# Optimization experiments

Hardware: AMD Instinct MI355X
Metric: run time of the kernel (lower is better)

The kernel has to match this reference:

```python
import jax, jax.numpy as jnp
from jax import lax

D_MODEL = 1024
BATCH = 16
SEQ = 256
DEPTH = 2
DEC_BATCH = 2
DEC_SEQ = 2048

GRID_W = 64
N_EVEN = (DEPTH + 1) // 2
N_ODD = DEPTH // 2
N_DIR = 2
CONV_W = D_MODEL
CONV_TAPS = 3
WKV_W = D_MODEL
WKV_HEAD_DIM = 64
WKV_HEADS = WKV_W // WKV_HEAD_DIM
DECAY_RANK = 64
ICLR_RANK = 64
GN_EPS = 64e-5
GLA_HEADS = 4
GLA_DK_TOTAL = D_MODEL // 2
GLA_DV_TOTAL = D_MODEL
GLA_DK = GLA_DK_TOTAL // GLA_HEADS
GLA_DV = GLA_DV_TOTAL // GLA_HEADS
GLA_GATE_RANK = 16
GLA_GATE_NORM = 16.0
GLA_CHUNK = 64
EVEN_IN = 4 * CONV_W + 4 * WKV_W
ODD_IN = 2 * GLA_DK_TOTAL + 2 * GLA_DV_TOTAL
EVEN_SPLITS = [CONV_W, 2 * CONV_W, 3 * CONV_W, 4 * CONV_W, 4 * CONV_W + WKV_W, 4 * CONV_W + 2 * WKV_W, 4 * CONV_W + 3 * WKV_W]
ODD_SPLITS = [GLA_DK_TOTAL, 2 * GLA_DK_TOTAL, 2 * GLA_DK_TOTAL + GLA_DV_TOTAL]
NORM_EPS = 1e-6


def _rmsnorm(x, g):
    xf = x.astype(jnp.float32)
    y = xf * lax.rsqrt(jnp.mean(xf * xf, axis=-1, keepdims=True) + NORM_EPS)
    return (y * g.astype(jnp.float32)).astype(x.dtype)


def _short_conv(u, w, row_len):
    b, t, ch = u.shape
    ug = u.reshape(b, t // row_len, row_len, ch)
    up = jnp.pad(ug, ((0, 0), (0, 0), (1, 1), (0, 0)))
    y = w[0] * up[:, :, :-2] + w[1] * up[:, :, 1:-1] + w[2] * up[:, :, 2:]
    return y.reshape(b, t, ch)


def _orient(xf, xb):
    return jnp.stack([xf, jnp.flip(xb, axis=1)], axis=0)


def _unorient(o):
    return o[0] + jnp.flip(o[1], axis=1)


def _wkv7_scan(r, w, k, kk, a, v, s0):
    def step(s, inp):
        r_t, w_t, k_t, kk_t, a_t, v_t = inp
        s_kk = jnp.einsum('zbhvk,zbhk->zbhv', s, kk_t)
        s = (s * w_t[..., None, :] - s_kk[..., :, None] * (kk_t * a_t)[..., None, :]
             + v_t[..., :, None] * k_t[..., None, :])
        return s, jnp.einsum('zbhvk,zbhk->zbhv', s, r_t)
    xs = tuple(jnp.moveaxis(z, 2, 0) for z in (r, w, k, kk, a, v))
    s_fin, o = lax.scan(step, s0, xs)
    return jnp.moveaxis(o, 0, 2), s_fin


def _gla_chunk_scan(q, k, v, g, s0):
    z, b, t, h, _ = q.shape
    n = t // GLA_CHUNK

    def chunks(x):
        return x.reshape(z, b, n, GLA_CHUNK, h, x.shape[-1]).transpose(2, 0, 1, 4, 3, 5)

    mask = jnp.tril(jnp.ones((GLA_CHUNK, GLA_CHUNK), dtype=bool))

    def step(s, inp):
        q_c, k_c, v_c, g_c = inp
        bc = jnp.cumsum(g_c, axis=-2)
        b_last = bc[..., -1:, :]
        qe = q_c * jnp.exp(bc)
        ke = k_c * jnp.exp(-bc)
        att = jnp.where(mask, jnp.einsum('zbhid,zbhjd->zbhij', qe, ke), 0.0)
        o = jnp.einsum('zbhij,zbhje->zbhie', att, v_c) + jnp.einsum('zbhid,zbhde->zbhie', qe, s)
        s = (jnp.exp(b_last)[..., 0, :, None] * s
             + jnp.einsum('zbhjd,zbhje->zbhde', k_c * jnp.exp(b_last - bc), v_c))
        return s, o

    s_fin, o = lax.scan(step, s0, (chunks(q), chunks(k), chunks(v), chunks(g)))
    o = o.transpose(1, 2, 0, 4, 3, 5).reshape(z, b, t, h, v.shape[-1])
    return o, s_fin


def _mixer_conv_wkv(h, s0, row_len, w_in, w_out, conv_w, w0, w1, w2, a0, a1, a2,
                    k_k, k_a, r_k, ln_w, ln_b):
    f32 = jnp.float32
    b, t, _ = h.shape
    heads = lambda z: z.reshape(z.shape[:-1] + (WKV_HEADS, WKV_HEAD_DIM))
    u, gb, gc, zc, r, k, v, zw = jnp.split(h @ w_in, EVEN_SPLITS, axis=-1)
    o_conv = jax.nn.silu(zc) * gb * _short_conv(gc * u, conv_w, row_len)
    hf = h.astype(f32)
    w_raw = w0[:, None, None, :] + jnp.einsum('zbtr,zrc->zbtc', jnp.tanh(jnp.einsum('btd,zdr->zbtr', hf, w1)), w2)
    decay = jnp.exp(-jnp.exp(-jax.nn.softplus(-w_raw) - 0.5))
    iclr = jax.nn.sigmoid(a0[:, None, None, :] + jnp.einsum('zbtr,zrc->zbtc', jnp.einsum('btd,zdr->zbtr', hf, a1), a2))
    rf, kf, vf = r.astype(f32), k.astype(f32), v.astype(f32)
    kk = heads(kf * k_k)
    kk = kk / jnp.maximum(jnp.sqrt(jnp.sum(kk * kk, axis=-1, keepdims=True)), 1e-12)
    k_mod = heads(kf[None] * (1.0 + (iclr - 1.0) * k_a))
    decay_h, iclr_h = heads(decay), heads(iclr)
    rh, vh = heads(rf), heads(vf)
    o, s_fin = _wkv7_scan(_orient(rh, rh), _orient(decay_h[0], decay_h[1]), _orient(k_mod[0], k_mod[1]),
                          _orient(kk, kk), _orient(iclr_h[0], iclr_h[1]), _orient(vh, vh), s0.astype(f32))
    o = _unorient(o)
    mu = jnp.mean(o, axis=-1, keepdims=True)
    var = jnp.mean(jnp.square(o - mu), axis=-1, keepdims=True)
    gn = ((o - mu) * lax.rsqrt(var + GN_EPS)).reshape(b, t, WKV_W) * ln_w + ln_b
    bonus = jnp.sum(rh[None] * k_mod * r_k, axis=(0, -1))[..., None] * vh
    o_wkv = (gn + bonus.reshape(b, t, WKV_W)) * jax.nn.silu(zw.astype(f32))
    y = jnp.concatenate([o_conv, o_wkv.astype(h.dtype)], axis=-1) @ w_out
    return y, s_fin


def _mixer_gla(h, s0, w_in, w_out, gk1, gk2, gk_b, g_norm):
    f32 = jnp.float32
    b, t, _ = h.shape
    kh = lambda z: z.reshape(z.shape[:-1] + (GLA_HEADS, GLA_DK))
    vhd = lambda z: z.reshape(z.shape[:-1] + (GLA_HEADS, GLA_DV))
    q, k, v, zg = jnp.split(h @ w_in, ODD_SPLITS, axis=-1)
    hf = h.astype(f32)
    g = jax.nn.log_sigmoid(jnp.einsum('zbtr,zrc->zbtc', jnp.einsum('btd,zdr->zbtr', hf, gk1), gk2)
                           + gk_b[:, None, None, :]) / GLA_GATE_NORM
    g = kh(g)
    qh = kh(q.astype(f32) * GLA_DK ** -0.5)
    khh = kh(k.astype(f32))
    vh = vhd(v.astype(f32))
    o, s_fin = _gla_chunk_scan(_orient(qh, qh), _orient(khh, khh), _orient(vh, vh),
                               _orient(g[0], g[1]), s0.astype(f32))
    o = _unorient(o)
    o = o * lax.rsqrt(jnp.mean(o * o, axis=-1, keepdims=True) + NORM_EPS) * g_norm
    o = o.reshape(b, t, GLA_DV_TOTAL) * jax.nn.silu(zg.astype(f32))
    return o.astype(h.dtype) @ w_out, s_fin


def _trunk(x, cvec, s_wkv, s_gla, row_len, norm_g, ada_w, ada_b, final_g, even, odd):
    f32 = jnp.float32
    new_wkv, new_gla = [], []
    cf = jax.nn.silu(cvec.astype(f32))
    for l in range(DEPTH):
        mod = cf @ ada_w[l].astype(f32) + ada_b[l].astype(f32)
        shift, scale, gate = jnp.split(mod[:, None, :], 3, axis=-1)
        h = (_rmsnorm(x, norm_g[l]).astype(f32) * (1.0 + scale) + shift).astype(x.dtype)
        i = l // 2
        if l % 2 == 0:
            y, s = _mixer_conv_wkv(h, jnp.swapaxes(s_wkv[:, i], 0, 1), row_len, *[p[i] for p in even])
            new_wkv.append(jnp.swapaxes(s, 0, 1))
        else:
            y, s = _mixer_gla(h, jnp.swapaxes(s_gla[:, i], 0, 1), *[p[i] for p in odd])
            new_gla.append(jnp.swapaxes(s, 0, 1))
        x = (x.astype(f32) + gate * y.astype(f32)).astype(x.dtype)
    return _rmsnorm(x, final_g), jnp.stack(new_wkv, axis=1), jnp.stack(new_gla, axis=1)


def setup_inputs(seed: int = 0) -> dict:
    key = jax.random.key(seed)
    ks = iter(jax.random.split(key, 40))
    f32 = jnp.float32
    nrm = lambda shape, s: jax.random.normal(next(ks), shape, f32) * s
    D = D_MODEL
    return {
        'x_prompt': nrm((BATCH, SEQ, D), 1.0),
        'x_sample': nrm((DEC_BATCH, DEC_SEQ, D), 1.0),
        'state_wkv': nrm((DEC_BATCH, N_EVEN, N_DIR, WKV_HEADS, WKV_HEAD_DIM, WKV_HEAD_DIM), 0.3),
        'state_gla': nrm((DEC_BATCH, N_ODD, N_DIR, GLA_HEADS, GLA_DK, GLA_DV), 0.3),
        'c': nrm((DEC_BATCH, D), 1.0),
        'c_ctx': nrm((D,), 1.0),
        'norm_g': 1.0 + nrm((DEPTH, D), 0.02),
        'ada_w': nrm((DEPTH, D, 3 * D), 0.5 * D ** -0.5),
        'ada_b': nrm((DEPTH, 3 * D), 0.01),
        'final_g': 1.0 + nrm((D,), 0.02),
        'e_w_in': nrm((N_EVEN, D, EVEN_IN), D ** -0.5),
        'e_w_out': nrm((N_EVEN, CONV_W + WKV_W, D), (CONV_W + WKV_W) ** -0.5),
        'conv_w': nrm((N_EVEN, CONV_TAPS, CONV_W), 0.5),
        'wkv_w0': jax.random.uniform(next(ks), (N_EVEN, N_DIR, WKV_W), f32, -6.0, 1.0),
        'wkv_w1': nrm((N_EVEN, N_DIR, D, DECAY_RANK), D ** -0.5),
        'wkv_w2': nrm((N_EVEN, N_DIR, DECAY_RANK, WKV_W), 0.1 * DECAY_RANK ** -0.5),
        'wkv_a0': nrm((N_EVEN, N_DIR, WKV_W), 0.5),
        'wkv_a1': nrm((N_EVEN, N_DIR, D, ICLR_RANK), D ** -0.5),
        'wkv_a2': nrm((N_EVEN, N_DIR, ICLR_RANK, WKV_W), 0.1 * ICLR_RANK ** -0.5),
        'wkv_k_k': 0.85 + nrm((N_EVEN, WKV_W), 0.1),
        'wkv_k_a': 1.0 + nrm((N_EVEN, WKV_W), 0.1),
        'wkv_r_k': nrm((N_EVEN, WKV_HEADS, WKV_HEAD_DIM), 0.1),
        'wkv_ln_w': 1.0 + nrm((N_EVEN, WKV_W), 0.02),
        'wkv_ln_b': nrm((N_EVEN, WKV_W), 0.01),
        'o_w_in': nrm((N_ODD, D, ODD_IN), D ** -0.5),
        'o_w_out': nrm((N_ODD, GLA_DV_TOTAL, D), GLA_DV_TOTAL ** -0.5),
        'gla_gk1': nrm((N_ODD, N_DIR, D, GLA_GATE_RANK), D ** -0.5),
        'gla_gk2': nrm((N_ODD, N_DIR, GLA_GATE_RANK, GLA_DK_TOTAL), GLA_GATE_RANK ** -0.5),
        'gla_gk_b': nrm((N_ODD, N_DIR, GLA_DK_TOTAL), 0.5),
        'gla_g_norm': 1.0 + nrm((N_ODD, GLA_DV), 0.02),
    }


def reference(x_prompt, x_sample, state_wkv, state_gla, c, c_ctx, norm_g, ada_w, ada_b, final_g,
              e_w_in, e_w_out, conv_w, wkv_w0, wkv_w1, wkv_w2, wkv_a0, wkv_a1, wkv_a2,
              wkv_k_k, wkv_k_a, wkv_r_k, wkv_ln_w, wkv_ln_b,
              o_w_in, o_w_out, gla_gk1, gla_gk2, gla_gk_b, gla_g_norm):
    even = (e_w_in, e_w_out, conv_w, wkv_w0, wkv_w1, wkv_w2, wkv_a0, wkv_a1, wkv_a2,
            wkv_k_k, wkv_k_a, wkv_r_k, wkv_ln_w, wkv_ln_b)
    odd = (o_w_in, o_w_out, gla_gk1, gla_gk2, gla_gk_b, gla_g_norm)
    n_ctx_req, ctx_len = x_prompt.shape[0], x_prompt.shape[1]
    zero_wkv = jnp.zeros((n_ctx_req,) + state_wkv.shape[1:], jnp.float32)
    zero_gla = jnp.zeros((n_ctx_req,) + state_gla.shape[1:], jnp.float32)
    y_prompt, new_state_wkv, new_state_gla = _trunk(x_prompt, c_ctx[None, :], zero_wkv, zero_gla, ctx_len,
                                                    norm_g, ada_w, ada_b, final_g, even, odd)
    y_sample, _, _ = _trunk(x_sample, c, state_wkv, state_gla, GRID_W,
                            norm_g, ada_w, ada_b, final_g, even, odd)
    return (y_prompt, y_sample, new_state_wkv, new_state_gla)
```

## Files before the change

### kernel.hip

```cpp
#include <hip/hip_runtime.h>
#include <hip/hip_cooperative_groups.h>
#include <cstdio>
namespace cg = cooperative_groups;

#define LAS __attribute__((address_space(3)))
typedef unsigned short bf16_t;
typedef short bf16x8 __attribute__((ext_vector_type(8)));
typedef float f32x4 __attribute__((ext_vector_type(4)));
typedef unsigned u32x4 __attribute__((ext_vector_type(4)));
typedef unsigned u32x2 __attribute__((ext_vector_type(2)));

#ifndef MULTI_LAUNCH
#define MULTI_LAUNCH 0
#endif

constexpr int D = 1024, NTOK = 8192, NPTOK = 4096;
constexpr int N0 = 8448;
constexpr int N1 = 3328;
constexpr int NTHR = 512;
constexpr int LDS_MAIN = 139264;
constexpr int LDS_BYTES = LDS_MAIN + 256;

constexpr size_t MB = 1024 * 1024;
constexpr size_t WS_CTL = 0;
constexpr size_t WS_MOD = 4096;
constexpr size_t WS_BON = WS_MOD + 2 * 3 * 3072 * 4;
constexpr size_t WS_BAR = 0x1A0000;
constexpr size_t WS_BT0 = 2 * MB;
constexpr size_t WS_WT0O = WS_BT0 + (size_t)N0 * 1024 * 2;
constexpr size_t WS_BT1 = WS_WT0O + (size_t)1024 * 2048 * 2;
constexpr size_t WS_WT1O = WS_BT1 + (size_t)N1 * 1024 * 2;
constexpr size_t WS_H = WS_WT1O + (size_t)1024 * 1024 * 2;
constexpr size_t WS_OC = WS_H + (size_t)NTOK * 1024 * 2;
constexpr size_t WS_X1 = WS_OC + (size_t)NTOK * 2048 * 2;
constexpr size_t WS_P = WS_X1 + (size_t)NTOK * 1024 * 4;
constexpr size_t WS_P2 = WS_P + 64 * MB;
constexpr size_t WS_END = WS_P + (size_t)NTOK * N0 * 2;

struct Params {
    const float* in[30];
    float* out;
    unsigned char* ws;
    int ph_lo, ph_hi;
};

__device__ __forceinline__ float bf2f(bf16_t h) { return __uint_as_float(((unsigned)h) << 16); }
__device__ __forceinline__ bf16_t f2bf(float f) { unsigned u = __float_as_uint(f); u += 0x7FFFu + ((u >> 16) & 1u); return (bf16_t)(u >> 16); }
__device__ __forceinline__ unsigned pack2(float lo, float hi) { return (unsigned)f2bf(lo) | ((unsigned)f2bf(hi) << 16); }
__device__ __forceinline__ float bflo(unsigned w) { return __uint_as_float(w << 16); }
__device__ __forceinline__ float bfhi(unsigned w) { return __uint_as_float(w & 0xFFFF0000u); }
__device__ __forceinline__ float fexp(float x) { return __builtin_amdgcn_exp2f(x * 1.44269504f); }
__device__ __forceinline__ float flog(float x) { return __builtin_amdgcn_logf(x) * 0.69314718f; }
__device__ __forceinline__ float silu(float x) { return x * __builtin_amdgcn_rcpf(1.f + fexp(-x)); }
__device__ __forceinline__ float wave_sum(float v) {
#pragma unroll
    for (int m = 32; m >= 1; m >>= 1) v += __shfl_xor(v, m, 64);
    return v;
// ... 148 lines not shown
#undef PG8_SB
#undef PG8_STAGE
#undef PG8_LDA
#undef PG8_LDB
#undef PG8_MMA
#undef PG8_WAIT_V
#undef PG8_WAIT_L
#undef PG8_BAR
#undef PG8_SCHED
}
}

struct TJob { const float* src; bf16_t* dst; int ldsrc, N, lddst, drow0, k0, n0; };
__device__ __forceinline__ TJob tjob_of(const Params& p, int t) {
    unsigned char* ws = p.ws;
    bf16_t* BT0 = (bf16_t*)(ws + WS_BT0); bf16_t* WT0O = (bf16_t*)(ws + WS_WT0O); bf16_t* BT1 = (bf16_t*)(ws + WS_BT1); bf16_t* WT1O = (bf16_t*)(ws + WS_WT1O);
    TJob j; int nnt;
    if (t < 1024) { j.src = p.in[10]; j.ldsrc = 8192; j.N = 8192; j.dst = BT0; j.lddst = 1024; j.drow0 = 0; nnt = 64; }
    else if (t < 1024 + 32) { t -= 1024; const int z = t >> 4; t &= 15; j.src = p.in[14] + (size_t)z * 1024 * 64; j.ldsrc = 64; j.N = 64; j.dst = BT0; j.lddst = 1024; j.drow0 = 8192 + z * 64; nnt = 1; }
    else if (t < 1024 + 64) { t -= 1024 + 32; const int z = t >> 4; t &= 15; j.src = p.in[17] + (size_t)z * 1024 * 64; j.ldsrc = 64; j.N = 64; j.dst = BT0; j.lddst = 1024; j.drow0 = 8320 + z * 64; nnt = 1; }
    else if (t < 1088 + 256) { t -= 1088; j.src = p.in[11]; j.ldsrc = 1024; j.N = 1024; j.dst = WT0O; j.lddst = 2048; j.drow0 = 0; nnt = 8; }
    else if (t < 1344 + 384) { t -= 1344; j.src = p.in[24]; j.ldsrc = 3072; j.N = 3072; j.dst = BT1; j.lddst = 1024; j.drow0 = 0; nnt = 24; }
    else if (t < 1728 + 32) { t -= 1728; const int z = t >> 4; t &= 15; j.src = p.in[26] + (size_t)z * 1024 * 16; j.ldsrc = 16; j.N = 16; j.dst = BT1; j.lddst = 1024; j.drow0 = 3072 + z * 16; nnt = 1; }
    else { t -= 1760; j.src = p.in[25]; j.ldsrc = 1024; j.N = 1024; j.dst = WT1O; j.lddst = 1024; j.drow0 = 0; nnt = 8; }
    j.k0 = (t / nnt) * 64; j.n0 = (t % nnt) * 128; return j;
}
__device__ __forceinline__ void tjob_load(const TJob& j, f32x4 (&r)[4]) {
    const int tid = threadIdx.x, c4 = (tid & 31) * 4;
#pragma unroll
    for (int i = 0; i < 4; ++i) { const int kk = (tid >> 5) + 16 * i;
        r[i] = (j.n0 + c4 < j.N) ? *(const f32x4*)(j.src + (size_t)(j.k0 + kk) * j.ldsrc + j.n0 + c4) : (f32x4){0.f, 0.f, 0.f, 0.f}; }
}

__device__ void phase_prologue(const Params& p, float* lds) {
    const int tid = threadIdx.x;
    unsigned char* ws = p.ws;
    bf16_t* BT1 = (bf16_t*)(ws + WS_BT1);
    float* MOD = (float*)(ws + WS_MOD);
    constexpr int NGEMV = 192, NT = 1888;
    for (int it = blockIdx.x; it < NGEMV; it += gridDim.x) {
        const int l = it / 96, j0 = (it % 96) * 32;
        float* sc = lds;
        float* red = lds + 3072;
        for (int i = tid; i < 3072; i += NTHR) { const int cnd = i >> 10, k = i & 1023; const float v = cnd == 0 ? p.in[5][k] : p.in[4][(cnd - 1) * 1024 + k]; sc[i] = silu(v); }
        __syncthreads();
        const int col = tid & 31, ksp = tid >> 5;
        float a0 = 0.f, a1 = 0.f, a2 = 0.f;
        const float* w = p.in[7] + (size_t)l * 1024 * 3072 + j0 + col;
#pragma unroll 16
        for (int k = ksp * 64; k < ksp * 64 + 64; ++k) { const float wv = w[(size_t)k * 3072]; a0 += sc[k] * wv; a1 += sc[1024 + k] * wv; a2 += sc[2048 + k] * wv; }
        red[(ksp * 3 + 0) * 32 + col] = a0; red[(ksp * 3 + 1) * 32 + col] = a1; red[(ksp * 3 + 2) * 32 + col] = a2;
        __syncthreads();
        if (tid < 96) { const int cnd = tid >> 5, cc = tid & 31; float s = 0.f; for (int q = 0; q < 16; ++q) s += red[(q * 3 + cnd) * 32 + cc];
            MOD[(l * 3 + cnd) * 3072 + j0 + cc] = s + p.in[8][l * 3072 + j0 + cc]; }
        __syncthreads();
    }
    { float* tile = lds;
      int it = (int)((blockIdx.x + 64u) % gridDim.x);
      f32x4 cur[4], nxt[4];
      TJob jc = tjob_of(p, it < NT ? it : 0);
      if (it < NT) tjob_load(jc, cur);
      for (; it < NT; it += gridDim.x) {
          const int c4 = (tid & 31) * 4;
#pragma unroll
          for (int i = 0; i < 4; ++i) { const int kk = (tid >> 5) + 16 * i; tile[kk * 129 + c4] = cur[i][0]; tile[kk * 129 + c4 + 1] = cur[i][1]; tile[kk * 129 + c4 + 2] = cur[i][2]; tile[kk * 129 + c4 + 3] = cur[i][3]; }
          const int itn = it + gridDim.x;
          const TJob jn = tjob_of(p, itn < NT ? itn : 0);
          if (itn < NT) tjob_load(jn, nxt);
          __syncthreads();
#pragma unroll
          for (int q = 0; q < 2; ++q) { const int idx = tid + q * NTHR; const int nn = idx >> 3, k8 = (idx & 7) * 8;
              if (jc.n0 + nn < jc.N) { u32x4 o; o.x = pk2(tile[(k8 + 0) * 129 + nn], tile[(k8 + 1) * 129 + nn]); o.y = pk2(tile[(k8 + 2) * 129 + nn], tile[(k8 + 3) * 129 + nn]);
                  o.z = pk2(tile[(k8 + 4) * 129 + nn], tile[(k8 + 5) * 129 + nn]); o.w = pk2(tile[(k8 + 6) * 129 + nn], tile[(k8 + 7) * 129 + nn]);
                  *(u32x4*)(jc.dst + (size_t)(jc.drow0 + jc.n0 + nn) * jc.lddst + jc.k0 + k8) = o; } }
          __syncthreads();
          jc = jn;
#pragma unroll
          for (int i = 0; i < 4; ++i) cur[i] = nxt[i];
      } }
    { u32x4* z = (u32x4*)(BT1 + (size_t)3104 * 1024); const int n = 224 * 1024 * 2 / 16;
      for (int i = blockIdx.x * NTHR + tid; i < n; i += gridDim.x * NTHR) z[i] = (u32x4){0u, 0u, 0u, 0u}; }
}

__device__ void phase_h(const Params& p, int layer, float* ldsf) {
    const int tid = threadIdx.x, wave = __builtin_amdgcn_readfirstlane(tid >> 6), lane = tid & 63, fr = lane & 15, fq = lane >> 4;
    unsigned char* ws = p.ws;
    const float* MOD = (const float*)(ws + WS_MOD);
    bf16_t* H = (bf16_t*)(ws + WS_H);
    float* X1 = (float*)(ws + WS_X1);
    const float* Y = (const float*)(ws + WS_P);
    bf16_t* HL = (bf16_t*)ldsf;
    for (int tb = blockIdx.x * 32; tb < NTOK; tb += gridDim.x * 32) {
#pragma unroll 1
        for (int q = 0; q < 4; ++q) { const int tl = wave * 4 + q, tok = tb + tl;
            const float* xr = tok < NPTOK ? p.in[0] + (size_t)tok * D : p.in[1] + (size_t)(tok - NPTOK) * D;
            const int cond = tok < NPTOK ? 0 : 1 + ((tok - NPTOK) >> 11);
            f32x4 xv[4]; float ss = 0.f;
#pragma unroll
            for (int i = 0; i < 4; ++i) { const int idx = i * 256 + lane * 4; xv[i] = *(const f32x4*)(xr + idx);
                if (layer == 1) { const f32x4 ya = *(const f32x4*)(Y + (size_t)tok * D + idx), yb = *(const f32x4*)(Y + (size_t)NTOK * D + (size_t)tok * D + idx);
                    const f32x4 gt = *(const f32x4*)(MOD + (0 * 3 + cond) * 3072 + 2048 + idx);
                    xv[i] = xv[i] + gt * (ya + yb); *(f32x4*)(X1 + (size_t)tok * D + idx) = xv[i]; }
                ss += xv[i][0] * xv[i][0] + xv[i][1] * xv[i][1] + xv[i][2] * xv[i][2] + xv[i][3] * xv[i][3]; }
            ss = wave_sum(ss);
            const float rstd = rsqrtf(ss * (1.f / 1024.f) + 1e-6f);
#pragma unroll
            for (int i = 0; i < 4; ++i) { const int idx = i * 256 + lane * 4;
                const f32x4 g = *(const f32x4*)(p.in[6] + layer * D + idx);
                const f32x4 sh = *(const f32x4*)(MOD + (layer * 3 + cond) * 3072 + idx), sc = *(const f32x4*)(MOD + (layer * 3 + cond) * 3072 + 1024 + idx);
                f32x4 h;
#pragma unroll
                for (int j = 0; j < 4; ++j) h[j] = xv[i][j] * rstd * g[j] * (1.f + sc[j]) + sh[j];
// ... 63 lines not shown
    return __int_as_float(__builtin_amdgcn_readlane(__float_as_int(v), 63));
}
__device__ __forceinline__ float wave_sum_lane63(float v) {
    v += __int_as_float(__builtin_amdgcn_update_dpp(0, __float_as_int(v), 0xB1, 0xF, 0xF, true));
    v += __int_as_float(__builtin_amdgcn_update_dpp(0, __float_as_int(v), 0x4E, 0xF, 0xF, true));
    v += __int_as_float(__builtin_amdgcn_update_dpp(0, __float_as_int(v), 0x141, 0xF, 0xF, true));
    v += __int_as_float(__builtin_amdgcn_update_dpp(0, __float_as_int(v), 0x140, 0xF, 0xF, true));
    v += __int_as_float(__builtin_amdgcn_update_dpp(0, __float_as_int(v), 0x142, 0xA, 0xF, false));
    v += __int_as_float(__builtin_amdgcn_update_dpp(0, __float_as_int(v), 0x143, 0xC, 0xF, false));
    return v;
}
__device__ __forceinline__ float fast_tanh(float x) { const float e = fexp(2.f * x); return 1.f - 2.f * __builtin_amdgcn_rcpf(1.f + e); }
__device__ __forceinline__ bf16x8 pack8h(float a0, float a1, float a2, float a3, float a4, float a5, float a6, float a7) {
    u32x4 w; w.x = pk2(a0, a1); w.y = pk2(a2, a3); w.z = pk2(a4, a5); w.w = pk2(a6, a7);
    return __builtin_bit_cast(bf16x8, w);
}

__device__ void wkv_unit(const Params& p, int u, float* ldsf) {
    const int tid0 = threadIdx.x, lane0 = tid0 & 63, w = __builtin_amdgcn_readfirstlane(tid0 >> 6), fr0 = lane0 & 15, fq0 = lane0 >> 4;
    unsigned char* ws = p.ws;
    unsigned char* lds = (unsigned char*)ldsf;
    const bf16_t* P = (const bf16_t*)(ws + WS_P);
    bf16_t* OD = (bf16_t*)(ws + WS_X1);
    float* BON = (float*)(ws + WS_BON);
    int z, b, hd, sgm, seqT, tok0; bool sample; const int T = 256;
    if (u < 512) { sample = true; z = u >> 8; b = (u >> 7) & 1; hd = (u >> 3) & 15; sgm = u & 7; seqT = 2048; tok0 = NPTOK + b * 2048; }
    else { const int q = u - 512; sample = false; z = q >> 8; b = (q >> 4) & 15; hd = q & 15; sgm = 0; seqT = 256; tok0 = b * 256; }
    const int qbase = sgm * 256;
    bf16_t* RHO = (bf16_t*)(ws + WS_H);
    float* GH = (float*)(ws + WS_BT0);
    bf16_t* TLW = (bf16_t*)(lds + 0);
    bf16_t* TLA = (bf16_t*)(lds + 9216);
    float* HT = (float*)(lds + 18432);
    bf16_t* KTr = (bf16_t*)(lds + 20480);
    bf16_t* BTr = (bf16_t*)(lds + 29696);
    bf16_t* KKH = (bf16_t*)(lds + 38912);
    bf16_t* RH = (bf16_t*)(lds + 48128);
    const bf16_t* VS = (const bf16_t*)(lds + 113664 + 2 * 8192);
    bf16_t* TA = (bf16_t*)(lds + 65536);
    bf16_t* NA = (bf16_t*)(lds + 70656);
    float* PC = (float*)(lds + 75776);
    bf16_t* KBm = (bf16_t*)(lds + 76800);
    float* MM = (float*)(lds + 97280);
    float* WA = (float*)(lds + 76800);
    bf16x8 bw[2];
    { const float* W2 = (w >> 2) ? p.in[18] : p.in[15];
#pragma unroll
      for (int ks = 0; ks < 2; ++ks) { float t8[8];
#pragma unroll
        for (int e = 0; e < 8; ++e) t8[e] = W2[(size_t)(z * 64 + ks * 32 + fq0 * 8 + e) * 1024 + hd * 64 + (w & 3) * 16 + fr0];
        bw[ks] = pack8h(t8[0], t8[1], t8[2], t8[3], t8[4], t8[5], t8[6], t8[7]); } }
    f32x4 Sacc[4];
#pragma unroll
    for (int kt = 0; kt < 4; ++kt) Sacc[kt] = (f32x4){0.f, 0.f, 0.f, 0.f};
    if (w >= 4) {
#pragma unroll
        for (int kt = 0; kt < 4; ++kt)
#pragma unroll
            for (int jj = 0; jj < 4; ++jj) Sacc[kt][jj] = (kt * 16 + fq0 * 4 + jj == (w - 4) * 16 + fr0) ? 1.f : 0.f; }
    const int ch = hd * 64 + lane0;
    const float w0c = p.in[13][z * 1024 + ch], a0c = p.in[16][z * 1024 + ch], kkc = p.in[19][ch], kac = p.in[20][ch], rkc = p.in[21][ch];
    bf16_t* RKV = (bf16_t*)(lds + 113664);
    u32x4 tlraw[2], rkvraw[3];
#define WKV_LOAD_RAW(tb_) do { \
        _Pragma("unroll") for (int h_ = 0; h_ < 2; ++h_) { const int idx_ = tid + h_ * NTHR; const int tau_ = idx_ >> 4, sg_ = idx_ & 15; const int t_ = z ? (seqT - 1 - (qbase + (tb_) + tau_)) : (qbase + (tb_) + tau_); \
            tlraw[h_] = *(const u32x4*)(P + (size_t)(tok0 + t_) * N0 + 8192 + (sg_ < 8 ? z * 64 + sg_ * 8 : 128 + z * 64 + (sg_ - 8) * 8)); } \
        { const int tau_ = tid >> 3, sg_ = tid & 7; const int t_ = z ? (seqT - 1 - (qbase + (tb_) + tau_)) : (qbase + (tb_) + tau_); const bf16_t* rp_ = P + (size_t)(tok0 + t_) * N0 + 4096 + hd * 64 + sg_ * 8; \
          rkvraw[0] = *(const u32x4*)rp_; rkvraw[1] = *(const u32x4*)(rp_ + 1024); rkvraw[2] = *(const u32x4*)(rp_ + 2048); } } while (0)
    { const int tid = tid0; WKV_LOAD_RAW(0); }
    __syncthreads();
#pragma unroll 1
    for (int tb = 0; tb < T; tb += 64) {
        int tid = tid0; asm volatile("" : "+v"(tid));
        const int lane = tid & 63, fr = lane & 15, fq = lane >> 4, c = lane;
        const int pcol = ((c >> 5) * 32) + (((c >> 2) & 3) * 8) + (((c >> 4) & 1) * 4) + (c & 3);
#pragma unroll
        for (int h = 0; h < 2; ++h) { const int idx = tid + h * NTHR; const int tau = idx >> 4, sg = idx & 15;
            u32x4 o = tlraw[h];
            if (sg < 8) { o.x = pk2(fast_tanh(bflo(o.x)), fast_tanh(bfhi(o.x))); o.y = pk2(fast_tanh(bflo(o.y)), fast_tanh(bfhi(o.y)));
                          o.z = pk2(fast_tanh(bflo(o.z)), fast_tanh(bfhi(o.z))); o.w = pk2(fast_tanh(bflo(o.w)), fast_tanh(bfhi(o.w))); }
            *(u32x4*)((sg < 8 ? TLW : TLA) + tau * 72 + (sg & 7) * 8) = o; }
#pragma unroll
        for (int h = 0; h < 3; ++h) *(u32x4*)(RKV + h * 4096 + (tid >> 3) * 64 + (tid & 7) * 8) = rkvraw[h];
        lds_barrier();
        if (tb + 64 < T) WKV_LOAD_RAW(tb + 64);
        { const bf16_t* TL = (w >> 2) ? TLA : TLW; float* WAo = WA + (w >> 2) * 64 * 68;
#pragma unroll
          for (int mt = 0; mt < 4; ++mt) { f32x4 acc = (f32x4){0.f, 0.f, 0.f, 0.f};
#pragma unroll
            for (int ks = 0; ks < 2; ++ks) { const bf16x8 a = *(const bf16x8*)(TL + (mt * 16 + fr) * 72 + ks * 32 + fq * 8);
                acc = __builtin_amdgcn_mfma_f32_16x16x32_bf16(a, bw[ks], acc, 0, 0, 0); }
#pragma unroll
            for (int jj = 0; jj < 4; ++jj) WAo[(mt * 16 + fq * 4 + jj) * 68 + (w & 3) * 16 + fr] = acc[jj]; } }
        lds_barrier();
        float kkv[8], kmv[8], bv[8], lwv[8], cum[8], rr[8];
        { float run = 0.f;
#pragma unroll
          for (int i = 0; i < 8; ++i) { const int tau = w * 8 + i; const int t = z ? (seqT - 1 - (qbase + tb + tau)) : (qbase + tb + tau); const int tokg = tok0 + t;
            const float wr_ = w0c + WA[tau * 68 + c], ap = a0c + WA[64 * 68 + tau * 68 + c];
            const float nx = -wr_; const float sp = fmaxf(nx, 0.f) + flog(1.f + fexp(-fabsf(nx)));
            const float lw = -fexp(-sp - 0.5f);
            const float iclr = __builtin_amdgcn_rcpf(1.f + fexp(-ap));
            const float kxi = bf2f(RKV[4096 + tau * 64 + c]); rr[i] = bf2f(RKV[tau * 64 + c]);
            const float kkraw = kxi * kkc;
            const float ssq = wave_sum_fast(kkraw * kkraw);
            const float kk = kkraw * __builtin_amdgcn_rsqf(fmaxf(ssq, 1e-24f));
            const float kmod = kxi * (1.f + (iclr - 1.f) * kac);
            const float bon = wave_sum_lane63(rr[i] * kmod * rkc);
            if (lane == 63) BON[((size_t)z * NTOK + tokg) * 16 + hd] = bon;
            run += lw;
            kkv[i] = kk; kmv[i] = kmod; bv[i] = kk * iclr; lwv[i] = lw; cum[i] = run; }
          HT[w * 64 + c] = run; }
        lds_barrier();
        { const float off = (w & 1) ? HT[(w - 1) * 64 + c] : 0.f; const int cn = w >> 1;
#pragma unroll
          for (int i = 0; i < 8; ++i) { const int tau = w * 8 + i; const int j = (w & 1) * 8 + i;
            const float cm = cum[i] + off;
            const float Pj = fexp(cm), ipj = fexp(-cm), pm1 = fexp(cm - lwv[i]);
            const unsigned kb2 = pk2(-bv[i] * ipj, kmv[i] * ipj);
            KTr[tau * 72 + pcol] = (bf16_t)(kb2 >> 16); BTr[tau * 72 + pcol] = f2bf_hw(bv[i] * ipj);
            const unsigned kr2 = pk2(kkv[i] * pm1, rr[i] * Pj);
            KKH[tau * 72 + pcol] = (bf16_t)(kr2 & 0xFFFFu); RH[tau * 72 + pcol] = (bf16_t)(kr2 >> 16);
            const int sU = (j >> 2) * 8 + (j & 3);
            KBm[(cn * 64 + c) * 40 + sU] = (bf16_t)(kb2 & 0xFFFFu); KBm[(cn * 64 + c) * 40 + sU + 4] = (bf16_t)(kb2 >> 16);
            if (j == 15) PC[cn * 64 + c] = Pj; } }
        lds_barrier();
#pragma unroll
        for (int q2 = 0; q2 < 2; ++q2) { const int id = w * 2 + q2; const int cn = id >> 2, which = id & 3;
          const bf16_t* Am = ((which & 1) ? KTr : BTr) + cn * 16 * 72; const bf16_t* Bm = ((which & 2) ? RH : KKH) + cn * 16 * 72;
          const f32x4 acc = mma_nt(Am, 72, Bm, 72, 64, (f32x4){0.f, 0.f, 0.f, 0.f}, fr, fq);
          f32x4 o;
#pragma unroll
          for (int jj = 0; jj < 4; ++jj) { const int i = fq * 4 + jj, j = fr; const bool keep = (which & 2) ? (i <= j) : (i < j); o[jj] = keep ? acc[jj] : 0.f; }
          *(f32x4*)(MM + (cn * 4 + which) * 256 + fr * 16 + fq * 4) = o; }
        lds_barrier();
        if (w < 4) { const int cn = w, col = lane >> 2, rg = lane & 3;
            const float* MbT = MM + (cn * 4 + 0) * 256 + rg * 4; const float* MkT = MM + (cn * 4 + 1) * 256 + rg * 4;
            float Tc[4], A1[4];
#pragma unroll
            for (int e = 0; e < 4; ++e) { Tc[e] = (rg * 4 + e == col) ? 1.f : 0.f; A1[e] = 0.f; }
#define INV_STEP(l, CTRL) do { const f32x4 mb = *(const f32x4*)(MbT + (l) * 16), mk = *(const f32x4*)(MkT + (l) * 16); \
                const float tl_ = __int_as_float(__builtin_amdgcn_update_dpp(0, __float_as_int(Tc[(l) & 3]), CTRL, 0xF, 0xF, true)); \
                Tc[0] -= mb[0] * tl_; Tc[1] -= mb[1] * tl_; Tc[2] -= mb[2] * tl_; Tc[3] -= mb[3] * tl_; \
                A1[0] += mk[0] * tl_; A1[1] += mk[1] * tl_; A1[2] += mk[2] * tl_; A1[3] += mk[3] * tl_; } while (0)
            INV_STEP(15, 0xFF); INV_STEP(14, 0xFF); INV_STEP(13, 0xFF); INV_STEP(12, 0xFF);
            INV_STEP(11, 0xAA); INV_STEP(10, 0xAA); INV_STEP(9, 0xAA); INV_STEP(8, 0xAA);
            INV_STEP(7, 0x55); INV_STEP(6, 0x55); INV_STEP(5, 0x55); INV_STEP(4, 0x55);
            INV_STEP(3, 0x00); INV_STEP(2, 0x00); INV_STEP(1, 0x00);
#undef INV_STEP
            u32x4 o; o.x = pk2(Tc[0], Tc[1]); o.y = pk2(Tc[2], Tc[3]); o.z = pk2(A1[0], A1[1]); o.w = pk2(A1[2], A1[3]);
            *(u32x4*)(TA + (cn * 16 + col) * 40 + rg * 8) = o; }
        else { const int cn = w - 4, j = lane & 15, ig = lane >> 4;
            const f32x4 nb = *(const f32x4*)(MM + (cn * 4 + 2) * 256 + j * 16 + ig * 4), nk = *(const f32x4*)(MM + (cn * 4 + 3) * 256 + j * 16 + ig * 4);
            u32x4 o; o.x = pk2(-nb[0], -nb[1]); o.y = pk2(-nb[2], -nb[3]); o.z = pk2(nk[0], nk[1]); o.w = pk2(nk[2], nk[3]);
            *(u32x4*)(NA + (cn * 16 + j) * 40 + ig * 8) = o; }
        lds_barrier();
        if (w < 4 || sample) {
            const int vb = w & 3;
#pragma unroll 1
            for (int cn = 0; cn < 4; ++cn) {
                bf16x8 sb[2];
#pragma unroll
                for (int ks = 0; ks < 2; ++ks) sb[ks] = pack8h(Sacc[2 * ks][0], Sacc[2 * ks][1], Sacc[2 * ks][2], Sacc[2 * ks][3], Sacc[2 * ks + 1][0], Sacc[2 * ks + 1][1], Sacc[2 * ks + 1][2], Sacc[2 * ks + 1][3]);
                f32x4 U0 = (f32x4){0.f, 0.f, 0.f, 0.f}, O = (f32x4){0.f, 0.f, 0.f, 0.f};
#pragma unroll
                for (int ks = 0; ks < 2; ++ks) { const bf16x8 a = *(const bf16x8*)(KKH + (cn * 16 + fr) * 72 + ks * 32 + fq * 8);
                    U0 = __builtin_amdgcn_mfma_f32_16x16x32_bf16(a, sb[ks], U0, 0, 0, 0);
                    const bf16x8 ar = *(const bf16x8*)(RH + (cn * 16 + fr) * 72 + ks * 32 + fq * 8);
                    O = __builtin_amdgcn_mfma_f32_16x16x32_bf16(ar, sb[ks], O, 0, 0, 0); }
                float vf[4];
#pragma unroll
                for (int e = 0; e < 4; ++e) vf[e] = (w < 4) ? bf2f(VS[(cn * 16 + fq * 4 + e) * 64 + vb * 16 + fr]) : 0.f;
                const bf16x8 bU0 = pack8h(U0[0], U0[1], U0[2], U0[3], vf[0], vf[1], vf[2], vf[3]);
                const bf16x8 ta = *(const bf16x8*)(TA + (cn * 16 + fr) * 40 + fq * 8);
                const f32x4 U = __builtin_amdgcn_mfma_f32_16x16x32_bf16(ta, bU0, (f32x4){0.f, 0.f, 0.f, 0.f}, 0, 0, 0);
                const bf16x8 bUV = pack8h(U[0], U[1], U[2], U[3], vf[0], vf[1], vf[2], vf[3]);
                const bf16x8 na = *(const bf16x8*)(NA + (cn * 16 + fr) * 40 + fq * 8);
                O = __builtin_amdgcn_mfma_f32_16x16x32_bf16(na, bUV, O, 0, 0, 0);
#pragma unroll
                for (int jj = 0; jj < 4; ++jj) { const int tau = cn * 16 + fq * 4 + jj; const int t = z ? (seqT - 1 - (qbase + tb + tau)) : (qbase + tb + tau);
                    if (w < 4) OD[((size_t)z * NTOK + tok0 + t) * 1024 + hd * 64 + vb * 16 + fr] = f2bf_hw(O[jj]);
                    else RHO[((size_t)z * 4096 + (tok0 - NPTOK) + t) * 1024 + hd * 64 + vb * 16 + fr] = f2bf_hw(O[jj]); }
#pragma unroll
                for (int kt = 0; kt < 4; ++kt) { const bf16x8 kb = *(const bf16x8*)(KBm + (cn * 64 + kt * 16 + fr) * 40 + fq * 8);
                    Sacc[kt] = __builtin_amdgcn_mfma_f32_16x16x32_bf16(kb, bUV, Sacc[kt], 0, 0, 0);
                    const f32x4 pc = *(const f32x4*)(PC + cn * 64 + kt * 16 + fq * 4);
                    Sacc[kt] = Sacc[kt] * pc; }
            }
        }
        lds_barrier();
    }
#undef WKV_LOAD_RAW
    if (!sample) { if (w < 4) { float* so = p.out + (size_t)2 * NPTOK * D + ((size_t)((b * 2 + z) * 16 + hd)) * 4096 + (size_t)(w * 16 + fr0) * 64;
#pragma unroll
        for (int kt = 0; kt < 4; ++kt)
#pragma unroll
            for (int jj = 0; jj < 4; ++jj) so[kt * 16 + fq0 * 4 + jj] = Sacc[kt][jj]; } }
    else { float* so = GH + ((size_t)u * 2 + (w >> 2)) * 4096 + (size_t)((w & 3) * 16 + fr0) * 64;
#pragma unroll
        for (int kt = 0; kt < 4; ++kt)
#pragma unroll
            for (int jj = 0; jj < 4; ++jj) so[kt * 16 + fq0 * 4 + jj] = Sacc[kt][jj]; }
    __syncthreads();
}

__device__ void wkv_fix_unit(const Params& p, int u, float* ldsf) {
    const int tid = threadIdx.x, lane = tid & 63, w = __builtin_amdgcn_readfirstlane(tid >> 6), fr = lane & 15, fq = lane >> 4;
    unsigned char* ws = p.ws;
    bf16_t* OD = (bf16_t*)(ws + WS_X1);
    const bf16_t* RHO = (const bf16_t*)(ws + WS_H);
    const float* GH = (const float*)(ws + WS_BT0);
    const int z = u >> 7, b = (u >> 6) & 1, hd = (u >> 2) & 15, vq = u & 3;
    float* SS = ldsf;
    float* GL = ldsf + 1024;
    bf16_t* SB = (bf16_t*)(ldsf + 1024 + 4096);
// ... 394 lines not shown
            __builtin_amdgcn_fence(__ATOMIC_ACQUIRE, "agent");
            xb_add(&bar[XB_XGEN(b.x)], 1u);
            asm volatile("s_waitcnt vmcnt(0)" ::: "memory");
        } else {
            XB_SPIN(xb_ld(&bar[XB_XGEN(b.x)]) == gen, bar);
            __builtin_amdgcn_fence(__ATOMIC_ACQUIRE, "agent");
            asm volatile("s_waitcnt vmcnt(0)" ::: "memory");
        }
    }
    __syncthreads();
}


constexpr int NPHASE = 14;
__global__ void __launch_bounds__(NTHR, 2) fwd_megakernel(Params p) {
    extern __shared__ __attribute__((aligned(16))) unsigned char smem[];
    float* ldsf = (float*)smem;
    LAS unsigned char* ldsl = (LAS unsigned char*)smem;
    unsigned char* ws = p.ws;
    volatile LAS unsigned* xst = (volatile LAS unsigned*)(ldsl + LDS_MAIN + 16);
    if (threadIdx.x == 0) { xst[0] = 0u; xst[1] = 0u; }
    __syncthreads();
    const XcdBarrier xbar = xcd_barrier_post((unsigned*)(ws + WS_BAR), xst);
    if (p.ph_lo < 0) cg::this_grid().sync();
#ifndef DUP_PHASE
#define DUP_PHASE -1
#endif
#define PHASE(n) if (p.ph_lo <= (n) && (n) < p.ph_hi && ((n) == p.ph_lo || (xcd_barrier(xbar), true))) for (int rep = 0; rep < ((n) == DUP_PHASE ? 2 : 1); ++rep, ((n) == DUP_PHASE ? (xcd_barrier(xbar), 0) : 0))
    PHASE(0) phase_prologue(p, ldsf);
    PHASE(1) phase_h(p, 0, ldsf);
    PHASE(2) { pg8::Gemm g{(const bf16_t*)(ws + WS_H), (const bf16_t*)(ws + WS_BT0), NTOK, 8192, 1024, 1024, 1}; pg8::Order S; S.init(NTOK, 8192, 1, gridDim.x, blockIdx.x);
               pg8::EpiBf16 E{(bf16_t*)(ws + WS_P), N0}; pg8::gemm_phase(ldsl, g, S, E); }
    PHASE(3) phase_mix0(p, ldsf, rep);
    PHASE(4) phase_wkv_fix(p, ldsf);
    PHASE(5) phase_wkv_post(p);
    PHASE(6) { pg8::Gemm g{(const bf16_t*)(ws + WS_OC), (const bf16_t*)(ws + WS_WT0O), NTOK, 1024, 1024, 2048, 2}; pg8::Order S; S.init(NTOK, 1024, 2, gridDim.x, blockIdx.x);
               pg8::EpiF32 E{(float*)(ws + WS_P), 1024, (size_t)NTOK * 1024}; pg8::gemm_phase(ldsl, g, S, E); }
    PHASE(7) phase_h(p, 1, ldsf);
    PHASE(8) { pg8::Gemm g{(const bf16_t*)(ws + WS_H), (const bf16_t*)(ws + WS_BT1), NTOK, N1, 1024, 1024, 1}; pg8::Order S; S.init(NTOK, N1, 1, gridDim.x, blockIdx.x);
               pg8::EpiBf16 E{(bf16_t*)(ws + WS_P), N1}; pg8::gemm_phase(ldsl, g, S, E); }
    PHASE(9) phase_gla_a(p, ldsf);
    PHASE(10) phase_gla_b(p, ldsf, rep);
    PHASE(11) phase_gla_post(p);
    PHASE(12) { pg8::Gemm g{(const bf16_t*)(ws + WS_OC), (const bf16_t*)(ws + WS_WT1O), NTOK, 1024, 512, 1024, 2}; pg8::Order S; S.init(NTOK, 1024, 2, gridDim.x, blockIdx.x);
                pg8::EpiF32 E{(float*)(ws + WS_P2), 1024, (size_t)NTOK * 1024}; pg8::gemm_phase(ldsl, g, S, E); }
    PHASE(13) phase_final(p);
}

extern "C" void kernel_launch(void* const* d_in, const int* in_sizes, int n_in, void* d_out, int out_size, void* d_ws, size_t ws_size, hipStream_t stream) {
    static int grid = 0;
    if (grid == 0) {
        if (n_in != 30 || ws_size < WS_END) { fprintf(stderr, "kernel_launch: unexpected n_in %d / ws_size %zu (need %zu)\n", n_in, ws_size, (size_t)WS_END); grid = -1; return; }
        int dev = 0, cus = 0, per_cu = 0;
        hipGetDevice(&dev);
        hipDeviceGetAttribute(&cus, hipDeviceAttributeMultiprocessorCount, dev);
        hipFuncSetAttribute((const void*)fwd_megakernel, hipFuncAttributeMaxDynamicSharedMemorySize, LDS_BYTES);
        hipOccupancyMaxActiveBlocksPerMultiprocessor(&per_cu, (const void*)fwd_megakernel, NTHR, LDS_BYTES);
        if (per_cu < 1) { fprintf(stderr, "kernel_launch: occupancy query returned %d\n", per_cu); per_cu = 1; }
        grid = cus * per_cu;
        (void)hipGetLastError();
    }
    if (grid < 0) return;
    hipMemsetAsync((char*)d_ws + WS_CTL, 0, 256, stream);
    hipMemsetAsync((char*)d_ws + WS_BAR, 0, XCD_BAR_WORDS * 4, stream);
    Params p{};
    for (int i = 0; i < 30; ++i) p.in[i] = (const float*)d_in[i];
    p.out = (float*)d_out; p.ws = (unsigned char*)d_ws;
#if MULTI_LAUNCH
    for (int ph = 0; ph < NPHASE; ++ph) { p.ph_lo = ph; p.ph_hi = ph + 1; hipLaunchKernelGGL(fwd_megakernel, dim3(grid), dim3(NTHR), LDS_BYTES, stream, p); }
#else
    p.ph_lo = 0; p.ph_hi = NPHASE;
    void* args[] = {&p};
    hipError_t e = hipLaunchCooperativeKernel((const void*)fwd_megakernel, dim3(grid), dim3(NTHR), args, LDS_BYTES, stream);
    if (e != hipSuccess) fprintf(stderr, "cooperative launch failed: %s (grid %d)\n", hipGetErrorString(e), grid);
#endif
}
```

Before: 778.6 us.

## Defer late weight transposes, batch WKV stores, and merge workspace memsets

Splits the prologue weight transpose so that only the even-layer weights are converted up front. The odd-layer and output-projection transposes move into the WKV fix phase, where they can fill idle time. Inside the WKV unit, bonus values are staged in LDS and written out coalesced, KB matrix entries are packed into 128-bit LDS stores, and output-store addressing is hoisted out of the loop. The control block is moved next to the barrier words so one memset replaces two launches. These are several unrelated tweaks, and the layout move assumes the workspace region after the barrier words is free.

```diff
diff --git a/kernel.hip b/kernel.hip
--- a/kernel.hip
+++ b/kernel.hip
@@ -22,7 +22,7 @@
 constexpr int LDS_BYTES = LDS_MAIN + 256;
 
 constexpr size_t MB = 1024 * 1024;
-constexpr size_t WS_CTL = 0;
+constexpr size_t WS_CTL = 0x1A0000 + 14336;
 constexpr size_t WS_MOD = 4096;
 constexpr size_t WS_BON = WS_MOD + 2 * 3 * 3072 * 4;
 constexpr size_t WS_BAR = 0x1A0000;
@@ -237,12 +237,39 @@
         r[i] = (j.n0 + c4 < j.N) ? *(const f32x4*)(j.src + (size_t)(j.k0 + kk) * j.ldsrc + j.n0 + c4) : (f32x4){0.f, 0.f, 0.f, 0.f}; }
 }
 
+__device__ void transpose_jobs(const Params& p, float* lds, int t_lo, int t_hi, int rot) {
+    const int tid = threadIdx.x;
+    float* tile = lds;
+    int it = t_lo + (int)((blockIdx.x + (unsigned)rot) % gridDim.x);
+    f32x4 cur[4], nxt[4];
+    TJob jc = tjob_of(p, it < t_hi ? it : t_lo);
+    if (it < t_hi) tjob_load(jc, cur);
+    for (; it < t_hi; it += gridDim.x) {
+        const int c4 = (tid & 31) * 4;
+#pragma unroll
+        for (int i = 0; i < 4; ++i) { const int kk = (tid >> 5) + 16 * i; tile[kk * 129 + c4] = cur[i][0]; tile[kk * 129 + c4 + 1] = cur[i][1]; tile[kk * 129 + c4 + 2] = cur[i][2]; tile[kk * 129 + c4 + 3] = cur[i][3]; }
+        const int itn = it + gridDim.x;
+        const TJob jn = tjob_of(p, itn < t_hi ? itn : t_lo);
+        if (itn < t_hi) tjob_load(jn, nxt);
+        __syncthreads();
+#pragma unroll
+        for (int q = 0; q < 2; ++q) { const int idx = tid + q * NTHR; const int nn = idx >> 3, k8 = (idx & 7) * 8;
+            if (jc.n0 + nn < jc.N) { u32x4 o; o.x = pk2(tile[(k8 + 0) * 129 + nn], tile[(k8 + 1) * 129 + nn]); o.y = pk2(tile[(k8 + 2) * 129 + nn], tile[(k8 + 3) * 129 + nn]);
+                o.z = pk2(tile[(k8 + 4) * 129 + nn], tile[(k8 + 5) * 129 + nn]); o.w = pk2(tile[(k8 + 6) * 129 + nn], tile[(k8 + 7) * 129 + nn]);
+                *(u32x4*)(jc.dst + (size_t)(jc.drow0 + jc.n0 + nn) * jc.lddst + jc.k0 + k8) = o; } }
+        __syncthreads();
+        jc = jn;
+#pragma unroll
+        for (int i = 0; i < 4; ++i) cur[i] = nxt[i];
+    }
+}
+
 __device__ void phase_prologue(const Params& p, float* lds) {
     const int tid = threadIdx.x;
     unsigned char* ws = p.ws;
     bf16_t* BT1 = (bf16_t*)(ws + WS_BT1);
     float* MOD = (float*)(ws + WS_MOD);
-    constexpr int NGEMV = 192, NT = 1888;
+    constexpr int NGEMV = 192;
     for (int it = blockIdx.x; it < NGEMV; it += gridDim.x) {
         const int l = it / 96, j0 = (it % 96) * 32;
         float* sc = lds;
@@ -260,29 +287,12 @@
             MOD[(l * 3 + cnd) * 3072 + j0 + cc] = s + p.in[8][l * 3072 + j0 + cc]; }
         __syncthreads();
     }
-    { float* tile = lds;
-      int it = (int)((blockIdx.x + 64u) % gridDim.x);
-      f32x4 cur[4], nxt[4];
-      TJob jc = tjob_of(p, it < NT ? it : 0);
-      if (it < NT) tjob_load(jc, cur);
-      for (; it < NT; it += gridDim.x) {
-          const int c4 = (tid & 31) * 4;
-#pragma unroll
-          for (int i = 0; i < 4; ++i) { const int kk = (tid >> 5) + 16 * i; tile[kk * 129 + c4] = cur[i][0]; tile[kk * 129 + c4 + 1] = cur[i][1]; tile[kk * 129 + c4 + 2] = cur[i][2]; tile[kk * 129 + c4 + 3] = cur[i][3]; }
-          const int itn = it + gridDim.x;
-          const TJob jn = tjob_of(p, itn < NT ? itn : 0);
-          if (itn < NT) tjob_load(jn, nxt);
-          __syncthreads();
-#pragma unroll
-          for (int q = 0; q < 2; ++q) { const int idx = tid + q * NTHR; const int nn = idx >> 3, k8 = (idx & 7) * 8;
-              if (jc.n0 + nn < jc.N) { u32x4 o; o.x = pk2(tile[(k8 + 0) * 129 + nn], tile[(k8 + 1) * 129 + nn]); o.y = pk2(tile[(k8 + 2) * 129 + nn], tile[(k8 + 3) * 129 + nn]);
-                  o.z = pk2(tile[(k8 + 4) * 129 + nn], tile[(k8 + 5) * 129 + nn]); o.w = pk2(tile[(k8 + 6) * 129 + nn], tile[(k8 + 7) * 129 + nn]);
-                  *(u32x4*)(jc.dst + (size_t)(jc.drow0 + jc.n0 + nn) * jc.lddst + jc.k0 + k8) = o; } }
-          __syncthreads();
-          jc = jn;
-#pragma unroll
-          for (int i = 0; i < 4; ++i) cur[i] = nxt[i];
-      } }
+    transpose_jobs(p, lds, 0, 1088, 64);
+}
+__device__ void phase_late_weights(const Params& p, float* lds) {
+    const int tid = threadIdx.x;
+    bf16_t* BT1 = (bf16_t*)(p.ws + WS_BT1);
+    transpose_jobs(p, lds, 1088, 1888, 0);
     { u32x4* z = (u32x4*)(BT1 + (size_t)3104 * 1024); const int n = 224 * 1024 * 2 / 16;
       for (int i = blockIdx.x * NTHR + tid; i < n; i += gridDim.x * NTHR) z[i] = (u32x4){0u, 0u, 0u, 0u}; }
 }
@@ -412,6 +422,7 @@
     bf16_t* TLW = (bf16_t*)(lds + 0);
     bf16_t* TLA = (bf16_t*)(lds + 9216);
     float* HT = (float*)(lds + 18432);
+    float* BONL = (float*)(lds + 57344);
     bf16_t* KTr = (bf16_t*)(lds + 20480);
     bf16_t* BTr = (bf16_t*)(lds + 29696);
     bf16_t* KKH = (bf16_t*)(lds + 38912);
@@ -473,7 +484,7 @@
 #pragma unroll
             for (int jj = 0; jj < 4; ++jj) WAo[(mt * 16 + fq * 4 + jj) * 68 + (w & 3) * 16 + fr] = acc[jj]; } }
         lds_barrier();
-        float kkv[8], kmv[8], bv[8], lwv[8], cum[8], rr[8];
+        float kkv[8], kmv[8], bv[8], lwv[8], cum[8], rr[8], bonv[8];
         { float run = 0.f;
 #pragma unroll
           for (int i = 0; i < 8; ++i) { const int tau = w * 8 + i; const int t = z ? (seqT - 1 - (qbase + tb + tau)) : (qbase + tb + tau); const int tokg = tok0 + t;
@@ -486,13 +497,17 @@
             const float ssq = wave_sum_fast(kkraw * kkraw);
             const float kk = kkraw * __builtin_amdgcn_rsqf(fmaxf(ssq, 1e-24f));
             const float kmod = kxi * (1.f + (iclr - 1.f) * kac);
-            const float bon = wave_sum_lane63(rr[i] * kmod * rkc);
-            if (lane == 63) BON[((size_t)z * NTOK + tokg) * 16 + hd] = bon;
+            bonv[i] = wave_sum_lane63(rr[i] * kmod * rkc);
             run += lw;
             kkv[i] = kk; kmv[i] = kmod; bv[i] = kk * iclr; lwv[i] = lw; cum[i] = run; }
-          HT[w * 64 + c] = run; }
+          HT[w * 64 + c] = run;
+          if (lane == 63) {
+#pragma unroll
+            for (int i = 0; i < 8; ++i) BONL[w * 8 + i] = bonv[i]; } }
         lds_barrier();
+        if (tid < 64) { const int t = z ? (seqT - 1 - (qbase + tb + tid)) : (qbase + tb + tid); BON[((size_t)z * NTOK + tok0 + t) * 16 + hd] = BONL[tid]; }
         { const float off = (w & 1) ? HT[(w - 1) * 64 + c] : 0.f; const int cn = w >> 1;
+          unsigned kbq[8];
 #pragma unroll
           for (int i = 0; i < 8; ++i) { const int tau = w * 8 + i; const int j = (w & 1) * 8 + i;
             const float cm = cum[i] + off;
@@ -501,9 +516,13 @@
             KTr[tau * 72 + pcol] = (bf16_t)(kb2 >> 16); BTr[tau * 72 + pcol] = f2bf_hw(bv[i] * ipj);
             const unsigned kr2 = pk2(kkv[i] * pm1, rr[i] * Pj);
             KKH[tau * 72 + pcol] = (bf16_t)(kr2 & 0xFFFFu); RH[tau * 72 + pcol] = (bf16_t)(kr2 >> 16);
-            const int sU = (j >> 2) * 8 + (j & 3);
-            KBm[(cn * 64 + c) * 40 + sU] = (bf16_t)(kb2 & 0xFFFFu); KBm[(cn * 64 + c) * 40 + sU + 4] = (bf16_t)(kb2 >> 16);
-            if (j == 15) PC[cn * 64 + c] = Pj; } }
+            kbq[i] = kb2;
+            if (j == 15) PC[cn * 64 + c] = Pj; }
+#pragma unroll
+          for (int g = 0; g < 2; ++g) { u32x4 o;
+              o.x = (kbq[g * 4 + 0] & 0xFFFFu) | (kbq[g * 4 + 1] << 16); o.y = (kbq[g * 4 + 2] & 0xFFFFu) | (kbq[g * 4 + 3] << 16);
+              o.z = (kbq[g * 4 + 0] >> 16) | (kbq[g * 4 + 1] & 0xFFFF0000u); o.w = (kbq[g * 4 + 2] >> 16) | (kbq[g * 4 + 3] & 0xFFFF0000u);
+              *(u32x4*)(KBm + (cn * 64 + c) * 40 + ((w & 1) * 2 + g) * 8) = o; } }
         lds_barrier();
 #pragma unroll
         for (int q2 = 0; q2 < 2; ++q2) { const int id = w * 2 + q2; const int cn = id >> 2, which = id & 3;
@@ -537,6 +556,9 @@
         lds_barrier();
         if (w < 4 || sample) {
             const int vb = w & 3;
+            const int t0s = z ? (seqT - 1 - (qbase + tb)) : (qbase + tb);
+            const long tstep = z ? -1024 : 1024;
+            bf16_t* obase = (w < 4) ? OD + ((size_t)z * NTOK + tok0 + t0s) * 1024 + hd * 64 + vb * 16 + fr : RHO + ((size_t)z * 4096 + (tok0 - NPTOK) + t0s) * 1024 + hd * 64 + vb * 16 + fr;
 #pragma unroll 1
             for (int cn = 0; cn < 4; ++cn) {
                 bf16x8 sb[2];
@@ -558,9 +580,7 @@
                 const bf16x8 na = *(const bf16x8*)(NA + (cn * 16 + fr) * 40 + fq * 8);
                 O = __builtin_amdgcn_mfma_f32_16x16x32_bf16(na, bUV, O, 0, 0, 0);
 #pragma unroll
-                for (int jj = 0; jj < 4; ++jj) { const int tau = cn * 16 + fq * 4 + jj; const int t = z ? (seqT - 1 - (qbase + tb + tau)) : (qbase + tb + tau);
-                    if (w < 4) OD[((size_t)z * NTOK + tok0 + t) * 1024 + hd * 64 + vb * 16 + fr] = f2bf_hw(O[jj]);
-                    else RHO[((size_t)z * 4096 + (tok0 - NPTOK) + t) * 1024 + hd * 64 + vb * 16 + fr] = f2bf_hw(O[jj]); }
+                for (int jj = 0; jj < 4; ++jj) obase[(long)(cn * 16 + fq * 4 + jj) * tstep] = f2bf_hw(O[jj]);
 #pragma unroll
                 for (int kt = 0; kt < 4; ++kt) { const bf16x8 kb = *(const bf16x8*)(KBm + (cn * 64 + kt * 16 + fr) * 40 + fq * 8);
                     Sacc[kt] = __builtin_amdgcn_mfma_f32_16x16x32_bf16(kb, bUV, Sacc[kt], 0, 0, 0);
@@ -1021,7 +1041,7 @@
     PHASE(2) { pg8::Gemm g{(const bf16_t*)(ws + WS_H), (const bf16_t*)(ws + WS_BT0), NTOK, 8192, 1024, 1024, 1}; pg8::Order S; S.init(NTOK, 8192, 1, gridDim.x, blockIdx.x);
                pg8::EpiBf16 E{(bf16_t*)(ws + WS_P), N0}; pg8::gemm_phase(ldsl, g, S, E); }
     PHASE(3) phase_mix0(p, ldsf, rep);
-    PHASE(4) phase_wkv_fix(p, ldsf);
+    PHASE(4) { phase_wkv_fix(p, ldsf); phase_late_weights(p, ldsf); }
     PHASE(5) phase_wkv_post(p);
     PHASE(6) { pg8::Gemm g{(const bf16_t*)(ws + WS_OC), (const bf16_t*)(ws + WS_WT0O), NTOK, 1024, 1024, 2048, 2}; pg8::Order S; S.init(NTOK, 1024, 2, gridDim.x, blockIdx.x);
                pg8::EpiF32 E{(float*)(ws + WS_P), 1024, (size_t)NTOK * 1024}; pg8::gemm_phase(ldsl, g, S, E); }
@@ -1050,8 +1070,8 @@
         (void)hipGetLastError();
     }
     if (grid < 0) return;
-    hipMemsetAsync((char*)d_ws + WS_CTL, 0, 256, stream);
-    hipMemsetAsync((char*)d_ws + WS_BAR, 0, XCD_BAR_WORDS * 4, stream);
+    static_assert(XCD_BAR_WORDS * 4 <= 14336, "barrier words overlap the queue counters");
+    hipMemsetAsync((char*)d_ws + WS_BAR, 0, 14336 + 256, stream);
     Params p{};
     for (int i = 0; i < 30; ++i) p.in[i] = (const float*)d_in[i];
     p.out = (float*)d_out; p.ws = (unsigned char*)d_ws;
```

Measured after the change: 766.8 us. About the same (-1.5%).
